# Kernel optimization log

Measured on AMD Instinct MI355X. Metric: run time of the kernel, lower is better.

The kernel has to match this reference:

```python
"""Two layers of a hybrid streaming encoder trunk (Griffin-style parallel gated merge of a
short gated-convolution mixer and a multi-scale causal pooling mixer, sandwich RMSNorm,
squared-ReLU MLP), run for two request groups that share the same weights.

Inputs:
  x_prompt   (BATCH, SEQ, D_MODEL)          first SEQ frames of BATCH new streams (positions 0..SEQ-1)
  x_sample   (DEC_BATCH, DEC_SEQ, D_MODEL)  next frames of DEC_BATCH running streams (positions PAST_LEN..)
  cache_conv (DEPTH, DEC_BATCH, CONV_W-1, D_CONV)    last 2 conv-input rows (C * v) per layer
  cache_pool (DEPTH, DEC_BATCH, POOL_HIST, D_POOL)   last 15 pooling-input rows per layer
  weights stacked with a leading DEPTH axis.
Outputs (tuple):
  y_prompt          (BATCH, SEQ, D_MODEL)
  y_sample          (DEC_BATCH, DEC_SEQ, D_MODEL)
  conv_state_prompt (DEPTH, BATCH, CONV_W-1, D_CONV)
  pool_state_prompt (DEPTH, BATCH, POOL_HIST, D_POOL)
  conv_state_sample (DEPTH, DEC_BATCH, CONV_W-1, D_CONV)
  pool_state_sample (DEPTH, DEC_BATCH, POOL_HIST, D_POOL)
"""
import jax, jax.numpy as jnp
from jax import lax

D_MODEL = 1024
BATCH = 1
SEQ = 16384
DEPTH = 2
DEC_BATCH = 8
DEC_SEQ = 16
PAST_LEN = 2048

D_CONV = D_MODEL
CONV_W = 3
D_POOL = D_MODEL
POOL_WINDOWS = (2, 4, 8, 16)
N_POOL_GROUPS = len(POOL_WINDOWS)
POOL_GROUP = D_POOL // N_POOL_GROUPS
POOL_HIST = max(POOL_WINDOWS) - 1
N_BRANCH = 2
D_FF = 4 * D_MODEL
D_IN = 3 * D_CONV + D_POOL + N_BRANCH * D_MODEL
EPS = 1e-6


def rms_norm(x, g):
    xf = x.astype(jnp.float32)
    y = xf * lax.rsqrt(jnp.mean(xf * xf, axis=-1, keepdims=True) + EPS)
    return (y * g.astype(jnp.float32)).astype(x.dtype)


def short_conv_branch(b, c, v, conv_state, conv_w):
    z = c * v
    zp = jnp.concatenate([conv_state.astype(z.dtype), z], axis=1)
    T = z.shape[1]
    y = conv_w[0] * zp[:, 0:T]
    for k in range(1, CONV_W):
        y = y + conv_w[k] * zp[:, k:k + T]
    return b * y, zp[:, -(CONV_W - 1):]


def pool_branch(p, pool_state, start, pool_w, pool_scale):
    T = p.shape[1]
    pp = jnp.concatenate([pool_state.astype(p.dtype), p], axis=1)
    ppf = pp.astype(jnp.float32)
    cs = jnp.pad(lax.cumsum(ppf, axis=1), ((0, 0), (1, 0), (0, 0)))
    pos = start + jnp.arange(T, dtype=jnp.int32)
    cur = ppf[:, POOL_HIST:]
    outs = []
    for gi, w in enumerate(POOL_WINDOWS):
        sl = slice(gi * POOL_GROUP, (gi + 1) * POOL_GROUP)
        hi = cs[:, POOL_HIST + 1:POOL_HIST + 1 + T, sl]
        lo = cs[:, POOL_HIST + 1 - w:POOL_HIST + 1 - w + T, sl]
        cnt = jnp.minimum(pos + 1, w).astype(jnp.float32)[None, :, None]
        outs.append((hi - lo) / cnt - cur[..., sl])
    d = jnp.stack(outs, axis=2).astype(p.dtype)
    y = jnp.einsum('btgc,gce->btge', d, pool_w).reshape(p.shape[0], T, D_POOL)
    return y * pool_scale, pp[:, -POOL_HIST:]


def trunk_layer(x, conv_state, pool_state, start, w_in, b_gate, conv_w, w_conv_out,
                pool_w, pool_scale, w_pool_out, w_o, g_mix_pre, g_mix_post,
                w_up, w_down, g_ffn_pre, g_ffn_post):
    h = rms_norm(x, g_mix_pre)
    proj = h @ w_in
    b, c, v, p, gates = jnp.split(
        proj, [D_CONV, 2 * D_CONV, 3 * D_CONV, 3 * D_CONV + D_POOL], axis=-1)
    gates = jax.nn.sigmoid(gates + b_gate)
    g_a, g_b = jnp.split(gates, N_BRANCH, axis=-1)
    ya, new_conv = short_conv_branch(b, c, v, conv_state, conv_w)
    yb, new_pool = pool_branch(p, pool_state, start, pool_w, pool_scale)
    merged = g_a * (ya @ w_conv_out) + g_b * (yb @ w_pool_out)
    x = x + rms_norm(merged @ w_o, g_mix_post)
    h = rms_norm(x, g_ffn_pre)
    f = jnp.square(jax.nn.relu(h @ w_up)) @ w_down
    x = x + rms_norm(f, g_ffn_post)
    return x, new_conv, new_pool


def run_trunk(x, conv_states, pool_states, start, w_in, b_gate, conv_w, w_conv_out,
              pool_w, pool_scale, w_pool_out, w_o, g_mix_pre, g_mix_post,
              w_up, w_down, g_ffn_pre, g_ffn_post):
    new_convs, new_pools = [], []
    for l in range(DEPTH):
        x, nc, npl = trunk_layer(
            x, conv_states[l], pool_states[l], start, w_in[l], b_gate[l], conv_w[l],
            w_conv_out[l], pool_w[l], pool_scale[l], w_pool_out[l], w_o[l],
            g_mix_pre[l], g_mix_post[l], w_up[l], w_down[l], g_ffn_pre[l], g_ffn_post[l])
        new_convs.append(nc)
        new_pools.append(npl)
    return x, jnp.stack(new_convs, axis=0), jnp.stack(new_pools, axis=0)


def setup_inputs(seed: int = 0) -> dict:
    key = jax.random.key(seed)
    ks = jax.random.split(key, 20)
    n = jax.random.normal
    f32 = jnp.float32
    return {
        "x_prompt": n(ks[0], (BATCH, SEQ, D_MODEL), f32),
        "x_sample": n(ks[1], (DEC_BATCH, DEC_SEQ, D_MODEL), f32),
        "cache_conv": n(ks[2], (DEPTH, DEC_BATCH, CONV_W - 1, D_CONV), f32),
        "cache_pool": n(ks[3], (DEPTH, DEC_BATCH, POOL_HIST, D_POOL), f32),
        "w_in": n(ks[4], (DEPTH, D_MODEL, D_IN), f32) * D_MODEL ** -0.5,
        "b_gate": n(ks[5], (DEPTH, N_BRANCH * D_MODEL), f32) * 0.1,
        "conv_w": n(ks[6], (DEPTH, CONV_W, D_CONV), f32) * CONV_W ** -0.5,
        "w_conv_out": n(ks[7], (DEPTH, D_CONV, D_MODEL), f32) * D_CONV ** -0.5,
        "pool_w": n(ks[8], (DEPTH, N_POOL_GROUPS, POOL_GROUP, POOL_GROUP), f32) * POOL_GROUP ** -0.5,
        "pool_scale": 1.0 + 0.1 * n(ks[9], (DEPTH, D_POOL), f32),
        "w_pool_out": n(ks[10], (DEPTH, D_POOL, D_MODEL), f32) * D_POOL ** -0.5,
        "w_o": n(ks[11], (DEPTH, D_MODEL, D_MODEL), f32) * D_MODEL ** -0.5,
        "g_mix_pre": 1.0 + 0.05 * n(ks[12], (DEPTH, D_MODEL), f32),
        "g_mix_post": 1.0 + 0.05 * n(ks[13], (DEPTH, D_MODEL), f32),
        "w_up": n(ks[14], (DEPTH, D_MODEL, D_FF), f32) * D_MODEL ** -0.5,
        "w_down": n(ks[15], (DEPTH, D_FF, D_MODEL), f32) * D_FF ** -0.5,
        "g_ffn_pre": 1.0 + 0.05 * n(ks[16], (DEPTH, D_MODEL), f32),
        "g_ffn_post": 1.0 + 0.05 * n(ks[17], (DEPTH, D_MODEL), f32),
    }


def reference(x_prompt, x_sample, cache_conv, cache_pool, w_in, b_gate, conv_w, w_conv_out,
              pool_w, pool_scale, w_pool_out, w_o, g_mix_pre, g_mix_post,
              w_up, w_down, g_ffn_pre, g_ffn_post):
    weights = (w_in, b_gate, conv_w, w_conv_out, pool_w, pool_scale, w_pool_out, w_o,
               g_mix_pre, g_mix_post, w_up, w_down, g_ffn_pre, g_ffn_post)
    zero_conv = jnp.zeros((DEPTH, x_prompt.shape[0], CONV_W - 1, D_CONV), x_prompt.dtype)
    zero_pool = jnp.zeros((DEPTH, x_prompt.shape[0], POOL_HIST, D_POOL), x_prompt.dtype)
    y_prompt, conv_state_prompt, pool_state_prompt = run_trunk(
        x_prompt, zero_conv, zero_pool, 0, *weights)
    y_sample, conv_state_sample, pool_state_sample = run_trunk(
        x_sample, cache_conv, cache_pool, PAST_LEN, *weights)
    return (y_prompt, y_sample, conv_state_prompt, pool_state_prompt,
            conv_state_sample, pool_state_sample)
```

## Files before the change

kernel.hip:

```cpp
#include <hip/hip_runtime.h>
#include <hip/hip_cooperative_groups.h>
#include <cstdio>
namespace cg = cooperative_groups;

#ifndef SKELETON
#define SKELETON 0
#endif
#ifndef STOP_AFTER
#define STOP_AFTER 99
#endif
#ifndef PROBE
#define PROBE 0
#ifndef STAGGER_TICKS
#define STAGGER_TICKS 350
#endif
#endif
#ifndef USE_CG_ONLY
#define USE_CG_ONLY 0
#endif

#define LAS __attribute__((address_space(3)))
typedef unsigned short bf16_t;
typedef short bf16x8 __attribute__((ext_vector_type(8)));
typedef float f32x4 __attribute__((ext_vector_type(4)));
typedef unsigned u32x4 __attribute__((ext_vector_type(4)));
typedef unsigned u32x2 __attribute__((ext_vector_type(2)));

constexpr int D = 1024, DIN = 6144, DFF = 4096, NL = 2;
constexpr int MP = 16384, MS = 128, MTOT = MP + MS, MPAD = MP;
constexpr int SEQ_S = 16, NB_S = 8, PAST = 2048;
constexpr int BM = 256, BK = 64, HALF = 128, HTB = HALF * BK * 2, STAGE_BYTES = 8 * HTB, NXCD = 8, WGM = 8;
constexpr int LDS_BYTES = STAGE_BYTES + 64;
constexpr float EPS = 1e-6f;

constexpr size_t SLOT = (size_t)MPAD * 1024 * 2;
constexpr size_t WS_WIN = 6 * SLOT;
constexpr size_t WIN_BYTES = (size_t)DIN * D * 2;
constexpr size_t WL_WC = 0, WL_WP = 2097152, WL_WO = 4194304, WL_POOL = 6291456, WL_UP = 6815744, WL_DOWN = 15204352, WL_BYTES = 23592960;
constexpr size_t WS_WL = WS_WIN + WIN_BYTES;
constexpr size_t WS_BAR = WS_WL + NL * WL_BYTES;
constexpr size_t WS_SM = WS_BAR + 16384;
constexpr size_t SM_PROJ = 0, SM_M1 = 3145728, SM_YACC = 3670016, SM_FACC = 4194304, SM_HS = 4718592, SM_YAS = 4980736, SM_DDS = 5242880, SM_YBS = 5505024, SM_MRG = 5767168, SM_US = 6029312, SM_BYTES = 7077888;
constexpr size_t WS_END = WS_SM + SM_BYTES;

constexpr size_t O_Y = 0, O_CSP = (size_t)MTOT * D, O_PSP = O_CSP + NL * 2 * D, O_CSS = O_PSP + NL * 15 * D, O_PSS = O_CSS + (size_t)NL * NB_S * 2 * D;

struct Params {
    const float* in[18];
    float* out;
    unsigned char* ws;
    int nsteps, pad;
};

__device__ __forceinline__ unsigned cvt_pk_bf16(float lo, float hi) { unsigned r; asm volatile("v_cvt_pk_bf16_f32 %0, %1, %2" : "=v"(r) : "v"(lo), "v"(hi)); return r; }
__device__ __forceinline__ float bf_lo(unsigned w) { return __uint_as_float(w << 16); }
__device__ __forceinline__ float bf_hi(unsigned w) { return __uint_as_float(w & 0xffff0000u); }
__device__ __forceinline__ void st8(bf16_t* p, f32x4 a, f32x4 b) {
    u32x4 w; w.x = cvt_pk_bf16(a[0], a[1]); w.y = cvt_pk_bf16(a[2], a[3]); w.z = cvt_pk_bf16(b[0], b[1]); w.w = cvt_pk_bf16(b[2], b[3]);
    *(u32x4*)p = w;
}
__device__ __forceinline__ void ld8(const bf16_t* p, f32x4& a, f32x4& b) {
    const u32x4 w = *(const u32x4*)p;
    a[0] = bf_lo(w.x); a[1] = bf_hi(w.x); a[2] = bf_lo(w.y); a[3] = bf_hi(w.y);
    b[0] = bf_lo(w.z); b[1] = bf_hi(w.z); b[2] = bf_lo(w.w); b[3] = bf_hi(w.w);
}
__device__ __forceinline__ float sigmoidf_(float x) { return 1.0f / (1.0f + __expf(-x)); }
__device__ __forceinline__ float wave_sum(float v) {
#pragma unroll
    for (int o = 1; o < 64; o <<= 1) v += __shfl_xor(v, o);
    return v;
}
#define LDS_WAIT() asm volatile("s_waitcnt lgkmcnt(0)" ::: "memory")

#define XB_TMO      128
#define XB_XCNT(j)  (256  + 64 * (j))
#define XB_XSUB(j)  (1280 + 64 * (j))
#define XB_XGEN(j)  (2304 + 64 * (j))
#define XB_TOP      3328
#define XB_TOPGEN   3392
#define XCD_BAR_WORDS 3456
#define XB_SPIN_CAP (1u << 18)
__device__ __forceinline__ unsigned xb_ld(unsigned* p)              { return __hip_atomic_load(p, __ATOMIC_RELAXED, __HIP_MEMORY_SCOPE_AGENT); }
__device__ __forceinline__ unsigned xb_add(unsigned* p, unsigned v) { return __hip_atomic_fetch_add(p, v, __ATOMIC_RELAXED, __HIP_MEMORY_SCOPE_AGENT); }
__device__ __forceinline__ unsigned xb_xcc_id() { return (unsigned)__builtin_amdgcn_s_getreg((3 << 11) | 20) & 0xFu; }
#define XB_SPIN(cond, bar) do { unsigned _sp = 0; while (cond) { __builtin_amdgcn_s_sleep(1); \
    if ((++_sp & 255u) == 0u) { if (xb_ld(&(bar)[XB_TMO])) break; if (_sp > XB_SPIN_CAP) { atomicAdd(&(bar)[XB_TMO], 1u); break; } } } } while (0)
struct XcdBarrier { unsigned* bar; unsigned x; volatile LAS unsigned* st; };
__device__ __forceinline__ XcdBarrier xcd_barrier_post(unsigned* bar, volatile LAS unsigned* st) {
    XcdBarrier b; b.bar = bar; b.x = xb_xcc_id(); b.st = st;
    if (threadIdx.x == 0) (void)xb_add(&bar[XB_XCNT(b.x)], 1u);
    return b;
}
__device__ __forceinline__ void xcd_barrier_complete(unsigned* bar, unsigned x, unsigned& nloc, unsigned& nx) {
    const unsigned G = gridDim.x * gridDim.y * gridDim.z;
    unsigned sum, cnt, mine, sp = 0u;
    for (;;) {
        sum = 0u; cnt = 0u; mine = 0u;
#pragma unroll
        for (unsigned j = 0; j < 16; ++j) { const unsigned c = xb_ld(&bar[XB_XCNT(j)]); sum += c; cnt += (c > 0u) ? 1u : 0u; mine = (j == x) ? c : mine; }
        if (sum == G) break;
        __builtin_amdgcn_s_sleep(1);
        if ((++sp & 255u) == 0u) { if (xb_ld(&bar[XB_TMO])) break; if (sp > XB_SPIN_CAP) { atomicAdd(&bar[XB_TMO], 1u); break; } }
    }
    nloc = mine > 0u ? mine : 1u; nx = cnt > 0u ? cnt : 1u;
}
__device__ __forceinline__ void xcd_barrier(const XcdBarrier& b) {
    asm volatile("s_waitcnt vmcnt(0)" ::: "memory");
    __syncthreads();
    if (threadIdx.x == 0) {
        unsigned* bar = b.bar;
        __builtin_amdgcn_s_waitcnt(0);
        unsigned nloc = b.st[0], nx = b.st[1];
        if (nloc == 0u) { xcd_barrier_complete(bar, b.x, nloc, nx); b.st[0] = nloc; b.st[1] = nx; }
        const unsigned old = xb_add(&bar[XB_XSUB(b.x)], 1u);
        const unsigned gen = old / nloc;
        if (old + 1u == (gen + 1u) * nloc) {
            __builtin_amdgcn_fence(__ATOMIC_RELEASE, "agent");
            asm volatile("s_waitcnt vmcnt(0)" ::: "memory");
            const unsigned og = xb_add(&bar[XB_TOP], 1u);
            const unsigned tg = og / nx;
            if (og + 1u == (tg + 1u) * nx) xb_add(&bar[XB_TOPGEN], 1u);
            else XB_SPIN(xb_ld(&bar[XB_TOPGEN]) == tg, bar);
            __builtin_amdgcn_fence(__ATOMIC_ACQUIRE, "agent");
            xb_add(&bar[XB_XGEN(b.x)], 1u);
            asm volatile("s_waitcnt vmcnt(0)" ::: "memory");
        } else {
            XB_SPIN(xb_ld(&bar[XB_XGEN(b.x)]) == gen, bar);
            __builtin_amdgcn_fence(__ATOMIC_ACQUIRE, "agent");
            asm volatile("s_waitcnt vmcnt(0)" ::: "memory");
        }
    }
    __syncthreads();
}

__device__ __forceinline__ int lds_byte(int r, int c) { const int st = (r >> 4) * 2 + (c >> 5), rr = r & 15, cc = c & 31, ob = rr * 64 + cc * 2; return st * 1024 + (ob ^ (((ob >> 9) & 1) << 5)); }
__device__ __forceinline__ void stage_rc(int b, int& R, int& C) { const int st = b / 1024, sb = b % 1024, swz = sb ^ (((sb >> 9) & 1) << 5); R = (st >> 1) * 16 + swz / 64; C = (st & 1) * 32 + (swz % 64) / 2; }
__device__ __forceinline__ int perm32(int rho) { const int n = rho >> 4, i = rho & 15; return 8 * (i >> 2) + 4 * n + (i & 3); }

struct Unit { int pm, pn; };
struct Gemm { const bf16_t* A; const bf16_t* Bt; int lda, ldb, K, nM, nN, a_pn_off; };
struct StaticOrder {
    int nM, nN, nwg, G, c;
    __device__ void init(int nM_, int nN_, int G_, int c_) { nM = nM_; nN = nN_; nwg = nM * nN; G = G_; c = c_; }
    __device__ bool next(int i, Unit& u) const {
        const long L = (long)i * G + c; if (L >= nwg) return false;
        int wgid = (int)L; { const int q = nwg / NXCD, r = nwg % NXCD, xcd = wgid % NXCD, off = wgid / NXCD; wgid = (xcd < r ? xcd * (q + 1) : r * (q + 1) + (xcd - r) * q) + off; }
        const int nig = WGM * nN, gid = wgid / nig, fm = gid * WGM, gsz = (nM - fm) < WGM ? (nM - fm) : WGM;
        u.pm = fm + ((wgid % nig) % gsz); u.pn = (wgid % nig) / gsz; return true;
    }
};

enum { E_PROJ = 0, E_SCALE = 1, E_GATE = 2, E_GATEADD = 3, E_PLAIN = 4, E_RELU2 = 5 };
struct Epi { int id, ldc; bf16_t* o0; const bf16_t* x0; const bf16_t* x1; const float* vec; unsigned char* ws; };

__device__ __forceinline__ void epilogue(const Epi& E, const f32x4 (&acc)[2][2][4][2], const Unit& u) {
    int tl = threadIdx.x; asm volatile("" : "+v"(tl));
    const int wv = tl >> 6, ln = tl & 63, wr = wv >> 2, wc = wv & 3, fr = ln & 15, fq = ln >> 4;
    if (E.id == 99) return;
    const int row0 = u.pm * BM + wr * 64 + fr;
    const int colw = wc * 32 + 8 * fq;
    if (E.id == E_PROJ) {
        if (u.pn >= 4 && u.pn < 12) {
            const int ch = (u.pn - 4) * 128 + colw;
#pragma unroll
            for (int ai = 0; ai < 2; ++ai)
#pragma unroll
                for (int m = 0; m < 4; ++m) {
                    const size_t r = (size_t)(row0 + ai * HALF + m * 16);
                    st8((bf16_t*)(E.ws + 2 * SLOT) + r * D + ch, acc[ai][0][m][0] * acc[ai][1][m][0], acc[ai][0][m][1] * acc[ai][1][m][1]);
                }
        } else if (u.pn >= 16) {
            const int gc0 = (u.pn - 16) * BM;
            bf16_t* O = (bf16_t*)(E.ws + (gc0 < D ? 4 : 5) * SLOT);
            const int oc0 = gc0 & (D - 1);
#pragma unroll
            for (int bj = 0; bj < 2; ++bj) {
                const f32x4 b0 = *(const f32x4*)(E.vec + gc0 + bj * HALF + colw), b1 = *(const f32x4*)(E.vec + gc0 + bj * HALF + colw + 4);
#pragma unroll
                for (int ai = 0; ai < 2; ++ai)
#pragma unroll
                    for (int m = 0; m < 4; ++m) {
                        const size_t r = (size_t)(row0 + ai * HALF + m * 16);
                        f32x4 v0 = acc[ai][bj][m][0] + b0, v1 = acc[ai][bj][m][1] + b1;
#pragma unroll
                        for (int j = 0; j < 4; ++j) { v0[j] = sigmoidf_(v0[j]); v1[j] = sigmoidf_(v1[j]); }
                        st8(O + r * D + oc0 + bj * HALF + colw, v0, v1);
                    }
            }
        } else {
            bf16_t* O = (bf16_t*)(E.ws + (u.pn < 4 ? 1 : 3) * SLOT);
            const int oc0 = (u.pn & 3) * BM;
#pragma unroll
            for (int ai = 0; ai < 2; ++ai)
#pragma unroll
                for (int m = 0; m < 4; ++m) {
                    const size_t r = (size_t)(row0 + ai * HALF + m * 16);
#pragma unroll
                    for (int bj = 0; bj < 2; ++bj) st8(O + r * D + oc0 + bj * HALF + colw, acc[ai][bj][m][0], acc[ai][bj][m][1]);
                }
        }
        return;
    }
    const int col0 = u.pn * BM + colw;
    if (E.id == E_SCALE) {
#pragma unroll
        for (int bj = 0; bj < 2; ++bj) {
            const f32x4 s0 = *(const f32x4*)(E.vec + col0 + bj * HALF), s1 = *(const f32x4*)(E.vec + col0 + bj * HALF + 4);
#pragma unroll
            for (int ai = 0; ai < 2; ++ai)
#pragma unroll
                for (int m = 0; m < 4; ++m) {
                    const size_t r = (size_t)(row0 + ai * HALF + m * 16);
                    st8(E.o0 + r * E.ldc + col0 + bj * HALF, acc[ai][bj][m][0] * s0, acc[ai][bj][m][1] * s1);
                }
        }
    } else if (E.id == E_GATE) {
#pragma unroll
        for (int ai = 0; ai < 2; ++ai)
#pragma unroll
            for (int m = 0; m < 4; ++m) {
                const size_t r = (size_t)(row0 + ai * HALF + m * 16);
#pragma unroll
                for (int bj = 0; bj < 2; ++bj) {
                    f32x4 g0, g1; ld8(E.x0 + r * D + col0 + bj * HALF, g0, g1);
                    st8(E.o0 + r * E.ldc + col0 + bj * HALF, acc[ai][bj][m][0] * g0, acc[ai][bj][m][1] * g1);
                }
                if (m == 3) asm volatile("" ::: "memory");
            }
    } else if (E.id == E_GATEADD) {
#pragma unroll
        for (int ai = 0; ai < 2; ++ai)
#pragma unroll
            for (int m = 0; m < 4; ++m) {
                const size_t r = (size_t)(row0 + ai * HALF + m * 16);
#pragma unroll
                for (int bj = 0; bj < 2; ++bj) {
                    f32x4 g0, g1, a0, a1; ld8(E.x0 + r * D + col0 + bj * HALF, g0, g1); ld8(E.x1 + r * D + col0 + bj * HALF, a0, a1);
                    st8(E.o0 + r * E.ldc + col0 + bj * HALF, a0 + acc[ai][bj][m][0] * g0, a1 + acc[ai][bj][m][1] * g1);
                }
                if (m & 1) asm volatile("" ::: "memory");
            }
    } else if (E.id == E_RELU2) {
#pragma unroll
        for (int ai = 0; ai < 2; ++ai)
#pragma unroll
            for (int m = 0; m < 4; ++m) {
                const size_t r = (size_t)(row0 + ai * HALF + m * 16);
#pragma unroll
                for (int bj = 0; bj < 2; ++bj) {
                    f32x4 v0 = acc[ai][bj][m][0], v1 = acc[ai][bj][m][1];
#pragma unroll
                    for (int j = 0; j < 4; ++j) { const float a = fmaxf(v0[j], 0.f), b = fmaxf(v1[j], 0.f); v0[j] = a * a; v1[j] = b * b; }
                    st8(E.o0 + r * E.ldc + col0 + bj * HALF, v0, v1);
                }
            }
    } else {
#pragma unroll
        for (int ai = 0; ai < 2; ++ai)
#pragma unroll
            for (int m = 0; m < 4; ++m) {
                const size_t r = (size_t)(row0 + ai * HALF + m * 16);
#pragma unroll
                for (int bj = 0; bj < 2; ++bj) st8(E.o0 + r * E.ldc + col0 + bj * HALF, acc[ai][bj][m][0], acc[ai][bj][m][1]);
            }
    }
}

__device__ __forceinline__ void gemm_phase(LAS unsigned char* lds, const Gemm g, const StaticOrder& S, const Epi& E) {
    const int tid = threadIdx.x, wid = __builtin_amdgcn_readfirstlane(tid >> 6), lane = tid & 63, wr = wid >> 2, wc = wid & 3, fr = lane & 15, fq = lane >> 4;
    const int nt = g.K / BK;
    unsigned voffA[2], voffB[2];
#pragma unroll
    for (int i = 0; i < 2; ++i) { int R, C; stage_rc(tid * 16 + i * 8192, R, C); const int Rb = (R & ~31) + perm32(R & 31);
        voffA[i] = (unsigned)(R * g.lda + C) * 2u; voffB[i] = (unsigned)(Rb * g.ldb + C) * 2u; }
    const size_t kstep = (size_t)(BK * 2);
    const size_t hstepA = (size_t)HALF * g.lda * 2, hstepB = (size_t)HALF * g.ldb * 2;
    const size_t tstepA = 2 * hstepA, tstepB = 2 * hstepB;
    const size_t pnoffA = (size_t)g.a_pn_off * 2;
    const unsigned ldsw = (unsigned)wid * 1024u;
    const int aoff = lds_byte(wr * 64 + fr, fq * 8), boff = lds_byte(wc * 32 + fr, fq * 8);
#define PG8_SA(b, h) (((b) * 2 + (h)) * HTB)
#define PG8_SB(b, h) ((4 + (b) * 2 + (h)) * HTB)
#define PG8_STAGE(bufoff, gbase, voff) do { _Pragma("unroll") for (int _i = 0; _i < 2; ++_i) \
        __builtin_amdgcn_global_load_lds((const unsigned*)((const char*)(gbase) + (voff)[_i]), (LAS unsigned*)(lds + (bufoff) + ldsw + _i * 8192), 16, 0, 0); } while (0)
#define PG8_LDA(dst, b, h) do { _Pragma("unroll") for (int m = 0; m < 4; ++m) _Pragma("unroll") for (int k = 0; k < 2; ++k) dst[m][k] = *(const LAS bf16x8*)(lds + PG8_SA(b, h) + aoff + m * 2048 + k * 1024); } while (0)
#define PG8_LDB(dst, b, h) do { _Pragma("unroll") for (int n = 0; n < 2; ++n) _Pragma("unroll") for (int k = 0; k < 2; ++k) dst[n][k] = *(const LAS bf16x8*)(lds + PG8_SB(b, h) + boff + n * 2048 + k * 1024); } while (0)
#define PG8_MMA(ai, bj, At, Bt) do { __builtin_amdgcn_s_setprio(1); _Pragma("unroll") for (int m = 0; m < 4; ++m) _Pragma("unroll") for (int n = 0; n < 2; ++n) _Pragma("unroll") for (int k = 0; k < 2; ++k) \
        acc[ai][bj][m][n] = __builtin_amdgcn_mfma_f32_16x16x32_bf16(Bt[n][k], At[m][k], acc[ai][bj][m][n], 0, 0, 0); __builtin_amdgcn_s_setprio(0); } while (0)
#define PG8_WAIT_V(n) asm volatile("s_waitcnt vmcnt(" #n ")" ::: "memory")
#define PG8_WAIT_L(n) asm volatile("s_waitcnt lgkmcnt(" #n ")" ::: "memory")
#define PG8_BAR __builtin_amdgcn_s_barrier()
#define PG8_SCHED __builtin_amdgcn_sched_barrier(0)
    Unit cur, nxt; int ui = 0;
    if (!S.next(0, cur)) return;
    f32x4 acc[2][2][4][2];
#pragma unroll
    for (int a = 0; a < 2; ++a)
#pragma unroll
        for (int b = 0; b < 2; ++b)
#pragma unroll
            for (int m = 0; m < 4; ++m)
#pragma unroll
                for (int n = 0; n < 2; ++n) acc[a][b][m][n] = (f32x4){0.f, 0.f, 0.f, 0.f};
    bf16x8 At[4][2], B0[2][2], B1[2][2];
    const char* cA = (const char*)g.A + (size_t)cur.pm * tstepA + (size_t)cur.pn * pnoffA; const char* cB = (const char*)g.Bt + (size_t)cur.pn * tstepB;
    PG8_STAGE(PG8_SB(0, 0), cB, voffB); PG8_STAGE(PG8_SA(0, 0), cA, voffA); PG8_STAGE(PG8_SB(0, 1), cB + hstepB, voffB); PG8_STAGE(PG8_SA(0, 1), cA + hstepA, voffA);
    if (wr == 1) PG8_BAR;
    PG8_WAIT_V(4); PG8_BAR;
    PG8_STAGE(PG8_SB(1, 0), cB + kstep, voffB); PG8_STAGE(PG8_SA(1, 0), cA + kstep, voffA); PG8_STAGE(PG8_SB(1, 1), cB + hstepB + kstep, voffB);
    PG8_WAIT_V(6); PG8_BAR;
    for (;;) {
        const bool has_next = S.next(ui + 1, nxt);
        const char* nA = has_next ? (const char*)g.A + (size_t)nxt.pm * tstepA + (size_t)nxt.pn * pnoffA : cA; const char* nB = has_next ? (const char*)g.Bt + (size_t)nxt.pn * tstepB : cB;
        for (int t = 0; t < nt; t += 2) {
            const bool last = (t == nt - 2);
            const char* a1 = cA + (size_t)(t + 1) * kstep;
            const char* a2 = last ? nA : cA + (size_t)(t + 2) * kstep; const char* b2 = last ? nB : cB + (size_t)(t + 2) * kstep;
            const char* a3 = a2 + kstep; const char* b3 = b2 + kstep;
            PG8_LDB(B0, 0, 0); PG8_SCHED; PG8_LDA(At, 0, 0); PG8_STAGE(PG8_SA(1, 1), a1 + hstepA, voffA);
            PG8_WAIT_L(8); PG8_BAR; PG8_WAIT_L(0); PG8_MMA(0, 0, At, B0); PG8_BAR; PG8_SCHED;
            PG8_LDB(B1, 0, 1); PG8_STAGE(PG8_SB(0, 0), b2, voffB);
            PG8_BAR; PG8_WAIT_L(0); PG8_MMA(0, 1, At, B1); PG8_BAR;
            PG8_LDA(At, 0, 1); PG8_STAGE(PG8_SA(0, 0), a2, voffA);
            PG8_BAR; PG8_WAIT_L(0); PG8_MMA(1, 0, At, B0); PG8_BAR; PG8_SCHED;
            PG8_STAGE(PG8_SB(0, 1), b2 + hstepB, voffB);
            PG8_WAIT_V(6); PG8_BAR; PG8_MMA(1, 1, At, B1); PG8_BAR;
            PG8_LDB(B0, 1, 0); PG8_SCHED; PG8_LDA(At, 1, 0); PG8_STAGE(PG8_SA(0, 1), a2 + hstepA, voffA);
            PG8_WAIT_L(8); PG8_BAR; PG8_WAIT_L(0); PG8_MMA(0, 0, At, B0); PG8_BAR; PG8_SCHED;
            PG8_LDB(B1, 1, 1); PG8_STAGE(PG8_SB(1, 0), b3, voffB);
            PG8_BAR; PG8_WAIT_L(0); PG8_MMA(0, 1, At, B1); PG8_BAR;
            PG8_LDA(At, 1, 1); PG8_STAGE(PG8_SA(1, 0), a3, voffA);
            PG8_BAR; PG8_WAIT_L(0); PG8_MMA(1, 0, At, B0); PG8_BAR; PG8_SCHED;
            PG8_STAGE(PG8_SB(1, 1), b3 + hstepB, voffB);
            PG8_WAIT_V(6); PG8_BAR; PG8_MMA(1, 1, At, B1); PG8_BAR;
        }
        epilogue(E, acc, cur);
        if (!has_next) break;
#pragma unroll
        for (int a = 0; a < 2; ++a)
#pragma unroll
            for (int b = 0; b < 2; ++b)
#pragma unroll
                for (int m = 0; m < 4; ++m)
#pragma unroll
                    for (int n = 0; n < 2; ++n) acc[a][b][m][n] = (f32x4){0.f, 0.f, 0.f, 0.f};
        cur = nxt; cA = nA; cB = nB; ++ui;
    }
    PG8_WAIT_V(0);
    if (wr == 0) PG8_BAR;
    PG8_BAR;
#undef PG8_SA
#undef PG8_SB
#undef PG8_STAGE
#undef PG8_LDA
#undef PG8_LDB
#undef PG8_MMA
#undef PG8_WAIT_V
#undef PG8_WAIT_L
#undef PG8_BAR
#undef PG8_SCHED
}

__device__ __forceinline__ int win_dst_row(int n0) {
    if (n0 < D || n0 >= 3 * D) return n0;
    const int isv = n0 >= 2 * D, ch = n0 - (isv ? 2 * D : D);
    return D + (ch >> 7) * 256 + isv * 128 + (ch & 127);
}
__device__ __forceinline__ void transpose_item(const float* W, int K, int N, bf16_t* WT, int wperm, LAS float* scr, int item, int lane) {
    const int nblk = N / 32, kb = item / nblk, nb = item % nblk, k0 = 64 * kb, n0 = 32 * nb;
#pragma unroll 8
    for (int i = 0; i < 32; ++i) { const int kk = 2 * i + (lane >> 5); scr[kk * 33 + (lane & 31)] = W[(size_t)(k0 + kk) * N + n0 + (lane & 31)]; }
    LDS_WAIT(); asm volatile("" ::: "memory");
    const int c = lane & 7;
    const int drow0 = wperm ? win_dst_row(n0) : n0;
#pragma unroll
    for (int j = 0; j < 4; ++j) { const int n = (lane >> 3) + 8 * j; const LAS float* s = scr + (8 * c) * 33 + n;
        u32x4 o; o.x = cvt_pk_bf16(s[0 * 33], s[1 * 33]); o.y = cvt_pk_bf16(s[2 * 33], s[3 * 33]); o.z = cvt_pk_bf16(s[4 * 33], s[5 * 33]); o.w = cvt_pk_bf16(s[6 * 33], s[7 * 33]);
        *(u32x4*)(WT + (size_t)(drow0 + n) * K + k0 + 8 * c) = o; }
    LDS_WAIT(); asm volatile("" ::: "memory");
}
__device__ __forceinline__ void transpose_matrix(const float* W, int K, int N, bf16_t* WT, int wperm, LAS float* scr, int gw, int NGW, int lane, int& off) {
    const int nitems = (K / 64) * (N / 32);
    int start = gw - (off % NGW); if (start < 0) start += NGW;
    for (int it = start; it < nitems; it += NGW) transpose_item(W, K, N, WT, wperm, scr, it, lane);
    off += nitems;
}

enum { SE_F32 = 0, SE_SCALE = 1, SE_GATE = 2, SE_GATEADD = 3, SE_RELU2 = 4 };
struct SkGemm { int emode, lda, ldb, ldc, nCB, K, cbPerGrp, grpK, nKS; const bf16_t* A; const bf16_t* Bt; void* C; const float* projs; const float* vec; float* m1; };
__device__ __forceinline__ void skinny_gemm(LAS unsigned char* lds, const SkGemm& g, int task0, int tstride) {
    int tl = threadIdx.x; asm volatile("" : "+v"(tl));
    const int lane = tl & 63, wid = tl >> 6, fr = lane & 15, fq = lane >> 4;
    const int kw = g.K >> 3, nks = kw >> 5;
    for (int t = task0; t < g.nCB * g.nKS; t += tstride) {
        const int cb = t % g.nCB, ksl = t / g.nCB;
        const int kB = ksl * g.K + wid * kw, kA = kB + (cb / g.cbPerGrp) * g.grpK;
        f32x4 acc[8][2];
#pragma unroll
        for (int rb = 0; rb < 8; ++rb) { acc[rb][0] = (f32x4){0.f, 0.f, 0.f, 0.f}; acc[rb][1] = acc[rb][0]; }
        const bf16_t* bp = g.Bt + (size_t)(cb * 32 + fr) * g.ldb + kB + fq * 8;
        const bf16_t* ap = g.A + (size_t)fr * g.lda + kA + fq * 8;
        for (int ks = 0; ks < nks; ks += 2) {
            const bool two = ks + 1 < nks;
            bf16x8 a0[8], a1[8], b00, b01, b10, b11;
            b00 = *(const bf16x8*)(bp + ks * 32); b01 = *(const bf16x8*)(bp + (size_t)16 * g.ldb + ks * 32);
#pragma unroll
            for (int rb = 0; rb < 8; ++rb) a0[rb] = *(const bf16x8*)(ap + (size_t)rb * 16 * g.lda + ks * 32);
            if (two) {
                b10 = *(const bf16x8*)(bp + ks * 32 + 32); b11 = *(const bf16x8*)(bp + (size_t)16 * g.ldb + ks * 32 + 32);
#pragma unroll
                for (int rb = 0; rb < 8; ++rb) a1[rb] = *(const bf16x8*)(ap + (size_t)rb * 16 * g.lda + ks * 32 + 32);
            }
#pragma unroll
            for (int rb = 0; rb < 8; ++rb) {
                acc[rb][0] = __builtin_amdgcn_mfma_f32_16x16x32_bf16(b00, a0[rb], acc[rb][0], 0, 0, 0);
                acc[rb][1] = __builtin_amdgcn_mfma_f32_16x16x32_bf16(b01, a0[rb], acc[rb][1], 0, 0, 0);
            }
            if (two) {
#pragma unroll
                for (int rb = 0; rb < 8; ++rb) {
                    acc[rb][0] = __builtin_amdgcn_mfma_f32_16x16x32_bf16(b10, a1[rb], acc[rb][0], 0, 0, 0);
                    acc[rb][1] = __builtin_amdgcn_mfma_f32_16x16x32_bf16(b11, a1[rb], acc[rb][1], 0, 0, 0);
                }
            }
        }
#pragma unroll
        for (int rb = 0; rb < 8; ++rb)
#pragma unroll
            for (int c2 = 0; c2 < 2; ++c2) *(LAS f32x4*)(lds + wid * 16384 + ((rb * 2 + c2) * 64 + lane) * 16) = acc[rb][c2];
        __syncthreads();
#pragma unroll
        for (int h = 0; h < 2; ++h) {
            const int q = tl + h * 512, i = q >> 6, ls = q & 63;
            f32x4 v = *(const LAS f32x4*)(lds + q * 16);
#pragma unroll
            for (int w = 1; w < 8; ++w) v += *(const LAS f32x4*)(lds + w * 16384 + q * 16);
            const int row = (i >> 1) * 16 + (ls & 15), col = cb * 32 + (i & 1) * 16 + 4 * (ls >> 4);
            if (g.emode == SE_F32) *(f32x4*)((float*)g.C + (size_t)ksl * 128 * g.ldc + (size_t)row * g.ldc + col) = v;
            else if (g.emode == SE_GATE || g.emode == SE_GATEADD) {
                const int go = g.emode == SE_GATE ? 0 : D;
                f32x4 gt = *(const f32x4*)(g.projs + (size_t)row * DIN + 4 * D + go + col) + *(const f32x4*)(g.vec + go + col);
#pragma unroll
                for (int j = 0; j < 4; ++j) gt[j] = sigmoidf_(gt[j]);
                if (g.emode == SE_GATE) *(f32x4*)(g.m1 + (size_t)row * D + col) = gt * v;
                else { const f32x4 o = *(const f32x4*)(g.m1 + (size_t)row * D + col) + gt * v;
                    u32x2 w2; w2.x = cvt_pk_bf16(o[0], o[1]); w2.y = cvt_pk_bf16(o[2], o[3]); *(u32x2*)((bf16_t*)g.C + (size_t)row * g.ldc + col) = w2; }
            } else {
                f32x4 o;
                if (g.emode == SE_SCALE) o = v * *(const f32x4*)(g.vec + col);
                else {
#pragma unroll
                    for (int j = 0; j < 4; ++j) { const float u = fmaxf(v[j], 0.f); o[j] = u * u; }
                }
                u32x2 w2; w2.x = cvt_pk_bf16(o[0], o[1]); w2.y = cvt_pk_bf16(o[2], o[3]); *(u32x2*)((bf16_t*)g.C + (size_t)row * g.ldc + col) = w2;
            }
        }
        __syncthreads();
    }
}

__global__ void __launch_bounds__(512, 2) fwd_megakernel(Params p) {
    extern __shared__ __attribute__((aligned(16))) unsigned char shm[];
    LAS unsigned char* lds = (LAS unsigned char*)shm;
    cg::grid_group grid = cg::this_grid();
    const int tid = threadIdx.x;
    const int G = (int)gridDim.x, NGW = G * 8;
    unsigned char* ws = p.ws;
    bf16_t* S0 = (bf16_t*)(ws + 0 * SLOT); bf16_t* S1 = (bf16_t*)(ws + 1 * SLOT); bf16_t* S2 = (bf16_t*)(ws + 2 * SLOT);
    bf16_t* S3 = (bf16_t*)(ws + 3 * SLOT); bf16_t* S5 = (bf16_t*)(ws + 5 * SLOT);
    bf16_t* WIN = (bf16_t*)(ws + WS_WIN);
    unsigned char* sm = ws + WS_SM;
    float* PROJS = (float*)(sm + SM_PROJ); float* M1S = (float*)(sm + SM_M1);
    bf16_t* HS = (bf16_t*)(sm + SM_HS); bf16_t* YAS = (bf16_t*)(sm + SM_YAS); bf16_t* DDS = (bf16_t*)(sm + SM_DDS);
    bf16_t* YBS = (bf16_t*)(sm + SM_YBS); bf16_t* MRGS = (bf16_t*)(sm + SM_MRG); bf16_t* US = (bf16_t*)(sm + SM_US);
    float* X = p.out + O_Y;

    volatile LAS unsigned* xbst = (volatile LAS unsigned*)(lds + STAGE_BYTES);
    if (tid == 0) { xbst[0] = 0u; xbst[1] = 0u; xbst[2] = 0u; xbst[3] = 0u; }
    __syncthreads();
    XcdBarrier xb = xcd_barrier_post((unsigned*)(ws + WS_BAR), xbst);
#define GRID_BAR() xcd_barrier(xb)

    {
        const int lane = tid & 63, wid = tid >> 6, gw = (int)blockIdx.x * 8 + wid;
        LAS float* scr = (LAS float*)(lds + wid * 16384);
        int off = 0;
        transpose_matrix(p.in[4], D, DIN, WIN, 1, scr, gw, NGW, lane, off);
        for (int l = 0; l < NL; ++l) {
            unsigned char* wl = ws + WS_WL + (size_t)l * WL_BYTES;
            transpose_matrix(p.in[7] + (size_t)l * D * D, D, D, (bf16_t*)(wl + WL_WC), 0, scr, gw, NGW, lane, off);
            transpose_matrix(p.in[10] + (size_t)l * D * D, D, D, (bf16_t*)(wl + WL_WP), 0, scr, gw, NGW, lane, off);
            transpose_matrix(p.in[11] + (size_t)l * D * D, D, D, (bf16_t*)(wl + WL_WO), 0, scr, gw, NGW, lane, off);
            for (int gi = 0; gi < 4; ++gi)
                transpose_matrix(p.in[8] + (size_t)l * 4 * 65536 + (size_t)gi * 65536, 256, 256, (bf16_t*)(wl + WL_POOL) + (size_t)gi * 65536, 0, scr, gw, NGW, lane, off);
            transpose_matrix(p.in[14] + (size_t)l * D * DFF, D, DFF, (bf16_t*)(wl + WL_UP), 0, scr, gw, NGW, lane, off);
            transpose_matrix(p.in[15] + (size_t)l * DFF * D, DFF, D, (bf16_t*)(wl + WL_DOWN), 0, scr, gw, NGW, lane, off);
        }
        const float* gpre = p.in[12];
        f32x4 gv[4];
#pragma unroll
        for (int j = 0; j < 4; ++j) gv[j] = *(const f32x4*)(gpre + lane * 4 + 256 * j);
        for (int r = gw; r < MTOT; r += NGW) {
            const float* xr = r < MP ? p.in[0] + (size_t)r * D : p.in[1] + (size_t)(r - MP) * D;
            bf16_t* hr = r < MP ? S0 + (size_t)r * D : HS + (size_t)(r - MP) * D;
            f32x4 v[4]; float s = 0.f;
#pragma unroll
            for (int j = 0; j < 4; ++j) { v[j] = *(const f32x4*)(xr + lane * 4 + 256 * j); s += (v[j][0] * v[j][0] + v[j][1] * v[j][1]) + (v[j][2] * v[j][2] + v[j][3] * v[j][3]); }
            const float rs = rsqrtf(wave_sum(s) * (1.f / D) + EPS);
#pragma unroll
            for (int j = 0; j < 4; ++j) { u32x2 o; o.x = cvt_pk_bf16(v[j][0] * rs * gv[j][0], v[j][1] * rs * gv[j][1]); o.y = cvt_pk_bf16(v[j][2] * rs * gv[j][2], v[j][3] * rs * gv[j][3]);
                *(u32x2*)(hr + lane * 4 + 256 * j) = o; }
        }
    }
    grid.sync();

    for (int step = 0; step < p.nsteps; ++step) {
        const int l = step / 10, ph = step - l * 10;
        int tid_s = threadIdx.x; asm volatile("" : "+v"(tid_s));
        const int lane = tid_s & 63, wid = tid_s >> 6, gw = (int)blockIdx.x * 8 + wid;
        unsigned char* wl = ws + WS_WL + (size_t)l * WL_BYTES;
        const float* bgate = p.in[5] + (size_t)l * 2 * D;
        Gemm g{S0, WIN, D, D, D, MP / BM, D / BM, 0};
        Epi E{E_PLAIN, D, S1, nullptr, nullptr, nullptr, ws};
        SkGemm sk{SE_F32, D, D, D, D / 32, D, 1 << 20, 0, 1, HS, WIN, PROJS, PROJS, bgate, M1S};
        bool is_gemm = true;
        switch (ph) {
        case 0:
            g.nN = DIN / BM; E.id = E_PROJ; E.vec = bgate;
            sk.ldc = DIN; sk.nCB = DIN / 32; sk.C = PROJS; break;
        case 2:
            g.Bt = (const bf16_t*)(wl + WL_POOL); g.ldb = 256; g.K = 256; g.nN = 4; g.a_pn_off = 256;
            E.id = E_SCALE; E.o0 = S2; E.vec = p.in[9] + (size_t)l * D;
            sk.emode = SE_SCALE; sk.A = DDS; sk.Bt = g.Bt; sk.ldb = 256; sk.K = 256; sk.cbPerGrp = 8; sk.grpK = 256; sk.C = YBS; sk.vec = E.vec; break;
        case 3:
            g.A = S1; g.Bt = (const bf16_t*)(wl + WL_WC); E.id = E_GATE; E.o0 = S3; E.x0 = (const bf16_t*)(ws + 4 * SLOT);
            sk.emode = SE_GATE; sk.A = YAS; sk.Bt = g.Bt; break;
        case 4:
            g.A = S2; g.Bt = (const bf16_t*)(wl + WL_WP); E.id = E_GATEADD; E.o0 = S0; E.x0 = S5; E.x1 = S3;
            sk.emode = SE_GATEADD; sk.A = YBS; sk.Bt = g.Bt; sk.C = MRGS; break;
        case 5:
            g.Bt = (const bf16_t*)(wl + WL_WO);
            sk.A = MRGS; sk.Bt = g.Bt; sk.K = 256; sk.nKS = 4; break;
        case 7:
            g.Bt = (const bf16_t*)(wl + WL_UP); g.nN = DFF / BM; E.id = E_RELU2; E.ldc = DFF;
            sk.emode = SE_RELU2; sk.Bt = g.Bt; sk.ldc = DFF; sk.nCB = DFF / 32; sk.C = US; break;
        case 8:
            g.A = S1; g.Bt = (const bf16_t*)(wl + WL_DOWN); g.lda = DFF; g.ldb = DFF; g.K = DFF; E.o0 = S5;
            sk.A = US; sk.lda = DFF; sk.Bt = g.Bt; sk.ldb = DFF; sk.K = D; sk.nKS = 4; break;
        default: is_gemm = false; break;
        }
        if (is_gemm) {
            skinny_gemm(lds, sk, (int)blockIdx.x, G);
            StaticOrder S; S.init(g.nM, g.nN, G, (int)blockIdx.x);
            gemm_phase(lds, g, S, E);
        } else if (ph == 1) {
            const float* cw = p.in[6] + (size_t)l * 3 * D;
            const float* cconv = p.in[2] + (size_t)l * NB_S * 2 * D;
            const float* cpool = p.in[3] + (size_t)l * NB_S * 15 * D;
            float* o_csp = p.out + O_CSP + (size_t)l * 2 * D;
            float* o_psp = p.out + O_PSP + (size_t)l * 15 * D;
            float* o_css = p.out + O_CSS + (size_t)l * NB_S * 2 * D;
            float* o_pss = p.out + O_PSS + (size_t)l * NB_S * 15 * D;
            constexpr int NSMP = MS / 2 * 4;
            constexpr int NSLOW = NSMP + 16 / 2 * 4;
            constexpr int NFAST = ((MP / 16 - 1) * 4 + 1) / 2;
            for (int it = gw; it < NSLOW + NFAST; it += NGW) {
                if (it < NSLOW) {
                    const int gi = it & 3, ch = gi * 256 + (lane & 31) * 8, w = 2 << gi;
                    const f32x4 w0a = *(const f32x4*)(cw + ch), w0b = *(const f32x4*)(cw + ch + 4);
                    const f32x4 w1a = *(const f32x4*)(cw + D + ch), w1b = *(const f32x4*)(cw + D + ch + 4);
                    const f32x4 w2a = *(const f32x4*)(cw + 2 * D + ch), w2b = *(const f32x4*)(cw + 2 * D + ch + 4);
                    const f32x4 zero4 = (f32x4){0.f, 0.f, 0.f, 0.f};
                    if (it < NSMP) {
                        const int rs = (it >> 2) * 2 + (lane >> 5), sb = rs >> 4, t = rs & 15;
                        const int cc = D + (ch >> 7) * 256 + (ch & 127);
                        const float* pr = PROJS + (size_t)rs * DIN;
                        const f32x4 b0 = *(const f32x4*)(pr + ch), b1 = *(const f32x4*)(pr + ch + 4);
                        const f32x4 z0a = *(const f32x4*)(pr + cc) * *(const f32x4*)(pr + cc + 128), z0b = *(const f32x4*)(pr + cc + 4) * *(const f32x4*)(pr + cc + 132);
                        const f32x4 p0a = *(const f32x4*)(pr + 3 * D + ch), p0b = *(const f32x4*)(pr + 3 * D + ch + 4);
                        f32x4 z1a, z1b, z2a, z2b;
                        if (t >= 1) { const float* q = pr - DIN; z1a = *(const f32x4*)(q + cc) * *(const f32x4*)(q + cc + 128); z1b = *(const f32x4*)(q + cc + 4) * *(const f32x4*)(q + cc + 132); }
                        else { const float* q = cconv + ((size_t)sb * 2 + 1) * D + ch; z1a = *(const f32x4*)q; z1b = *(const f32x4*)(q + 4); }
                        if (t >= 2) { const float* q = pr - 2 * DIN; z2a = *(const f32x4*)(q + cc) * *(const f32x4*)(q + cc + 128); z2b = *(const f32x4*)(q + cc + 4) * *(const f32x4*)(q + cc + 132); }
                        else { const float* q = cconv + ((size_t)sb * 2 + t) * D + ch; z2a = *(const f32x4*)q; z2b = *(const f32x4*)(q + 4); }
                        f32x4 sa = p0a, sb2 = p0b;
                        for (int i = 1; i < w; ++i) {
                            const float* q = (t - i >= 0) ? pr - (size_t)i * DIN + 3 * D + ch : cpool + ((size_t)sb * 15 + (15 + t - i)) * D + ch;
                            sa += *(const f32x4*)q; sb2 += *(const f32x4*)(q + 4);
                        }
                        const float ic = 1.0f / (float)w;
                        st8(YAS + (size_t)rs * D + ch, b0 * (w0a * z2a + w1a * z1a + w2a * z0a), b1 * (w0b * z2b + w1b * z1b + w2b * z0b));
                        st8(DDS + (size_t)rs * D + ch, sa * ic - p0a, sb2 * ic - p0b);
                        if (t >= SEQ_S - 2) { float* o = o_css + ((size_t)sb * 2 + (t - (SEQ_S - 2))) * D + ch; *(f32x4*)o = z0a; *(f32x4*)(o + 4) = z0b; }
                        if (t >= 1) { float* o = o_pss + ((size_t)sb * 15 + (t - 1)) * D + ch; *(f32x4*)o = p0a; *(f32x4*)(o + 4) = p0b; }
                    } else {
                        const int r = ((it - NSMP) >> 2) * 2 + (lane >> 5), t = r;
                        f32x4 b0, b1, z0a, z0b, z1a = zero4, z1b = zero4, z2a = zero4, z2b = zero4, p0a, p0b;
                        ld8(S1 + (size_t)r * D + ch, b0, b1);
                        ld8(S2 + (size_t)r * D + ch, z0a, z0b);
                        ld8(S3 + (size_t)r * D + ch, p0a, p0b);
                        if (t >= 1) ld8(S2 + (size_t)(r - 1) * D + ch, z1a, z1b);
                        if (t >= 2) ld8(S2 + (size_t)(r - 2) * D + ch, z2a, z2b);
                        f32x4 sa = p0a, sb2 = p0b;
                        for (int i = 1; i < w; ++i) if (t - i >= 0) { f32x4 qa, qb; ld8(S3 + (size_t)(r - i) * D + ch, qa, qb); sa += qa; sb2 += qb; }
                        const int cnt = t + 1 < w ? t + 1 : w;
                        const float ic = 1.0f / (float)cnt;
                        st8(S1 + (size_t)r * D + ch, b0 * (w0a * z2a + w1a * z1a + w2a * z0a), b1 * (w0b * z2b + w1b * z1b + w2b * z0b));
                        st8(S0 + (size_t)r * D + ch, sa * ic - p0a, sb2 * ic - p0b);
                    }
                } else {
                    const int hi = (it - NSLOW) * 2 + (lane >> 5);
                    if (hi < (MP / 16 - 1) * 4) {
                        const int gi = hi & 3, r0 = ((hi >> 2) + 1) * 16, ch = gi * 256 + (lane & 31) * 8, w = 2 << gi;
                        const float ic = 1.0f / (float)w;
                        const f32x4 w0a = *(const f32x4*)(cw + ch), w0b = *(const f32x4*)(cw + ch + 4);
                        const f32x4 w1a = *(const f32x4*)(cw + D + ch), w1b = *(const f32x4*)(cw + D + ch + 4);
                        const f32x4 w2a = *(const f32x4*)(cw + 2 * D + ch), w2b = *(const f32x4*)(cw + 2 * D + ch + 4);
                        f32x4 z1a, z1b, z2a, z2b;
                        ld8(S2 + (size_t)(r0 - 1) * D + ch, z1a, z1b);
                        ld8(S2 + (size_t)(r0 - 2) * D + ch, z2a, z2b);
                        f32x4 sa = (f32x4){0.f, 0.f, 0.f, 0.f}, sb2 = sa;
                        for (int i = 1; i < w; ++i) { f32x4 qa, qb; ld8(S3 + (size_t)(r0 - i) * D + ch, qa, qb); sa += qa; sb2 += qb; }
#pragma unroll 4
                        for (int k = 0; k < 16; ++k) {
                            const size_t ro = (size_t)(r0 + k) * D + ch;
                            f32x4 b0, b1, z0a, z0b, p0a, p0b, oa, ob;
                            ld8(S1 + ro, b0, b1);
                            ld8(S2 + ro, z0a, z0b);
                            ld8(S3 + ro, p0a, p0b);
                            ld8(S3 + ro - (size_t)(w - 1) * D, oa, ob);
                            sa += p0a; sb2 += p0b;
                            st8(S1 + ro, b0 * (w0a * z2a + w1a * z1a + w2a * z0a), b1 * (w0b * z2b + w1b * z1b + w2b * z0b));
                            st8(S0 + ro, sa * ic - p0a, sb2 * ic - p0b);
                            sa -= oa; sb2 -= ob;
                            z2a = z1a; z2b = z1b; z1a = z0a; z1b = z0b;
                            const int t = r0 + k;
                            if (t >= MP - 2) { float* o = o_csp + (size_t)(t - (MP - 2)) * D + ch; *(f32x4*)o = z0a; *(f32x4*)(o + 4) = z0b; }
                            if (t >= MP - 15) { float* o = o_psp + (size_t)(t - (MP - 15)) * D + ch; *(f32x4*)o = p0a; *(f32x4*)(o + 4) = p0b; }
                        }
                    }
                }
            }
            if (l + 1 < NL) {
                LAS float* scr = (LAS float*)(lds + wid * 16384);
                int off = 0;
                transpose_matrix(p.in[4] + (size_t)(l + 1) * D * DIN, D, DIN, WIN, 1, scr, gw, NGW, lane, off);
            }
        } else {
            const int half = ph == 6 ? 0 : 1;
            const bf16_t* Y = half == 0 ? S1 : S5;
            const float* gpost = (half == 0 ? p.in[13] : p.in[17]) + (size_t)l * D;
            const float* gnext = half == 0 ? p.in[16] + (size_t)l * D : p.in[12] + (size_t)(l + 1 < NL ? l + 1 : l) * D;
            const bool from_input = (l == 0 && half == 0);
            f32x4 gp[4], gn[4];
#pragma unroll
            for (int j = 0; j < 4; ++j) { gp[j] = *(const f32x4*)(gpost + lane * 4 + 256 * j); gn[j] = *(const f32x4*)(gnext + lane * 4 + 256 * j); }
            for (int r = gw; r < MTOT; r += NGW) {
                const float* xr = from_input ? (r < MP ? p.in[0] + (size_t)r * D : p.in[1] + (size_t)(r - MP) * D) : X + (size_t)r * D;
                bf16_t* hr = r < MP ? S0 + (size_t)r * D : HS + (size_t)(r - MP) * D;
                f32x4 xv[4], yv[4]; float s = 0.f;
#pragma unroll
                for (int j = 0; j < 4; ++j) {
                    xv[j] = *(const f32x4*)(xr + lane * 4 + 256 * j);
                    if (r < MP) {
                        const u32x2 wv = *(const u32x2*)(Y + (size_t)r * D + lane * 4 + 256 * j);
                        yv[j][0] = bf_lo(wv.x); yv[j][1] = bf_hi(wv.x); yv[j][2] = bf_lo(wv.y); yv[j][3] = bf_hi(wv.y);
                    } else { const float* q = PROJS + (size_t)(r - MP) * D + lane * 4 + 256 * j;
                        yv[j] = (*(const f32x4*)q + *(const f32x4*)(q + MS * D)) + (*(const f32x4*)(q + 2 * MS * D) + *(const f32x4*)(q + 3 * MS * D)); }
                    s += (yv[j][0] * yv[j][0] + yv[j][1] * yv[j][1]) + (yv[j][2] * yv[j][2] + yv[j][3] * yv[j][3]);
                }
                const float rs = rsqrtf(wave_sum(s) * (1.f / D) + EPS);
                float s2 = 0.f;
#pragma unroll
                for (int j = 0; j < 4; ++j) { xv[j] = xv[j] + yv[j] * rs * gp[j]; s2 += (xv[j][0] * xv[j][0] + xv[j][1] * xv[j][1]) + (xv[j][2] * xv[j][2] + xv[j][3] * xv[j][3]);
                    *(f32x4*)(X + (size_t)r * D + lane * 4 + 256 * j) = xv[j]; }
                const float rs2 = rsqrtf(wave_sum(s2) * (1.f / D) + EPS);
#pragma unroll
                for (int j = 0; j < 4; ++j) { u32x2 o; o.x = cvt_pk_bf16(xv[j][0] * rs2 * gn[j][0], xv[j][1] * rs2 * gn[j][1]); o.y = cvt_pk_bf16(xv[j][2] * rs2 * gn[j][2], xv[j][3] * rs2 * gn[j][3]);
                    *(u32x2*)(hr + lane * 4 + 256 * j) = o; }
            }
        }
        if (step + 1 < p.nsteps) GRID_BAR();
    }
}

extern "C" void kernel_launch(void* const* d_in, const int* in_sizes, int n_in, void* d_out, int out_size, void* d_ws, size_t ws_size, hipStream_t stream) {
    static int grid = 0;
    if (grid == 0) {
        if (n_in != 18 || ws_size < WS_END) { fprintf(stderr, "kernel_launch: unexpected n_in %d or ws_size %zu (< %zu)\n", n_in, ws_size, (size_t)WS_END); grid = -1; return; }
        int dev = 0, cus = 0, per_cu = 0;
        hipGetDevice(&dev);
        hipDeviceGetAttribute(&cus, hipDeviceAttributeMultiprocessorCount, dev);
        if (hipFuncSetAttribute((const void*)fwd_megakernel, hipFuncAttributeMaxDynamicSharedMemorySize, LDS_BYTES) != hipSuccess) { fprintf(stderr, "kernel_launch: hipFuncSetAttribute failed\n"); grid = -1; return; }
        if (hipOccupancyMaxActiveBlocksPerMultiprocessor(&per_cu, (const void*)fwd_megakernel, 512, LDS_BYTES) != hipSuccess || per_cu < 1) { fprintf(stderr, "kernel_launch: occupancy query failed (%d)\n", per_cu); grid = -1; return; }
        grid = cus * per_cu;
    }
    if (grid < 0) return;
    (void)hipMemsetAsync((unsigned char*)d_ws + WS_BAR, 0, 16384, stream);
    Params p{};
    for (int i = 0; i < 18; ++i) p.in[i] = (const float*)d_in[i];
    p.out = (float*)d_out; p.ws = (unsigned char*)d_ws; p.nsteps = NL * 10; p.pad = PROBE;
    void* args[] = {&p};
    hipError_t e = hipLaunchCooperativeKernel((const void*)fwd_megakernel, dim3(grid), dim3(512), args, LDS_BYTES, stream);
    if (e != hipSuccess) fprintf(stderr, "cooperative launch failed: %s (grid %d)\n", hipGetErrorString(e), grid);
}
```

Measured before the change: 1.637 ms.

## Replace grid barrier with per-row-tile dependency counters and tile-local work assignment

```diff
diff --git a/kernel.hip b/kernel.hip
--- a/kernel.hip
+++ b/kernel.hip
@@ -39,8 +39,9 @@
 constexpr size_t WL_WC = 0, WL_WP = 2097152, WL_WO = 4194304, WL_POOL = 6291456, WL_UP = 6815744, WL_DOWN = 15204352, WL_BYTES = 23592960;
 constexpr size_t WS_WL = WS_WIN + WIN_BYTES;
 constexpr size_t WS_BAR = WS_WL + NL * WL_BYTES;
-constexpr size_t WS_SM = WS_BAR + 16384;
-constexpr size_t SM_PROJ = 0, SM_M1 = 3145728, SM_YACC = 3670016, SM_FACC = 4194304, SM_HS = 4718592, SM_YAS = 4980736, SM_DDS = 5242880, SM_YBS = 5505024, SM_MRG = 5767168, SM_US = 6029312, SM_BYTES = 7077888;
+constexpr size_t CTL_BYTES = 49152, CTL_TCNT = 16384, CTL_GCNT = 32768, CTL_SCNT = 36864;
+constexpr size_t WS_SM = WS_BAR + CTL_BYTES;
+constexpr size_t SM_PROJ = 0, SM_M1 = 3145728, SM_HS = 3670016, SM_YAS = 3932160, SM_DDS = 4194304, SM_YBS = 4456448, SM_MRG = 4718592, SM_US = 4980736, SM_BYTES = 6029312;
 constexpr size_t WS_END = WS_SM + SM_BYTES;
 
 constexpr size_t O_Y = 0, O_CSP = (size_t)MTOT * D, O_PSP = O_CSP + NL * 2 * D, O_CSS = O_PSP + NL * 15 * D, O_PSS = O_CSS + (size_t)NL * NB_S * 2 * D;
@@ -55,9 +56,11 @@
 __device__ __forceinline__ unsigned cvt_pk_bf16(float lo, float hi) { unsigned r; asm volatile("v_cvt_pk_bf16_f32 %0, %1, %2" : "=v"(r) : "v"(lo), "v"(hi)); return r; }
 __device__ __forceinline__ float bf_lo(unsigned w) { return __uint_as_float(w << 16); }
 __device__ __forceinline__ float bf_hi(unsigned w) { return __uint_as_float(w & 0xffff0000u); }
+__device__ __forceinline__ void st16_wt(void* p, u32x4 w) { asm volatile("global_store_dwordx4 %0, %1, off sc1\n\ts_nop 1" :: "v"(p), "v"(w) : "memory"); }
+__device__ __forceinline__ void st8_wt(void* p, u32x2 w) { asm volatile("global_store_dwordx2 %0, %1, off sc1\n\ts_nop 1" :: "v"(p), "v"(w) : "memory"); }
 __device__ __forceinline__ void st8(bf16_t* p, f32x4 a, f32x4 b) {
     u32x4 w; w.x = cvt_pk_bf16(a[0], a[1]); w.y = cvt_pk_bf16(a[2], a[3]); w.z = cvt_pk_bf16(b[0], b[1]); w.w = cvt_pk_bf16(b[2], b[3]);
-    *(u32x4*)p = w;
+    st16_wt(p, w);
 }
 __device__ __forceinline__ void ld8(const bf16_t* p, f32x4& a, f32x4& b) {
     const u32x4 w = *(const u32x4*)p;
@@ -138,7 +141,7 @@
 __device__ __forceinline__ int perm32(int rho) { const int n = rho >> 4, i = rho & 15; return 8 * (i >> 2) + 4 * n + (i & 3); }
 
 struct Unit { int pm, pn; };
-struct Gemm { const bf16_t* A; const bf16_t* Bt; int lda, ldb, K, nM, nN, a_pn_off; };
+struct Gemm { const bf16_t* A; const bf16_t* Bt; int lda, ldb, K, nM, nN, a_pn_off, a_wrap_shift; size_t a_wrap_stride; };
 struct StaticOrder {
     int nM, nN, nwg, G, c;
     __device__ void init(int nM_, int nN_, int G_, int c_) { nM = nM_; nN = nN_; nwg = nM * nN; G = G_; c = c_; }
@@ -241,6 +244,7 @@
                 if (m & 1) asm volatile("" ::: "memory");
             }
     } else if (E.id == E_RELU2) {
+        bf16_t* O = (bf16_t*)(E.ws + (size_t)(1 + (u.pn >> 2)) * SLOT) + (u.pn & 3) * BM + colw;
 #pragma unroll
         for (int ai = 0; ai < 2; ++ai)
 #pragma unroll
@@ -251,7 +255,7 @@
                     f32x4 v0 = acc[ai][bj][m][0], v1 = acc[ai][bj][m][1];
 #pragma unroll
                     for (int j = 0; j < 4; ++j) { const float a = fmaxf(v0[j], 0.f), b = fmaxf(v1[j], 0.f); v0[j] = a * a; v1[j] = b * b; }
-                    st8(E.o0 + r * E.ldc + col0 + bj * HALF, v0, v1);
+                    st8(O + r * D + bj * HALF, v0, v1);
                 }
             }
     } else {
@@ -277,6 +281,8 @@
     const size_t hstepA = (size_t)HALF * g.lda * 2, hstepB = (size_t)HALF * g.ldb * 2;
     const size_t tstepA = 2 * hstepA, tstepB = 2 * hstepB;
     const size_t pnoffA = (size_t)g.a_pn_off * 2;
+    const int wsh = g.a_wrap_shift, wmask = (1 << wsh) - 1; const size_t wstride = g.a_wrap_stride;
+#define PG8_AOFF(t) ((size_t)((t) >> wsh) * wstride + (size_t)((t) & wmask) * kstep)
     const unsigned ldsw = (unsigned)wid * 1024u;
     const int aoff = lds_byte(wr * 64 + fr, fq * 8), boff = lds_byte(wc * 32 + fr, fq * 8);
 #define PG8_SA(b, h) (((b) * 2 + (h)) * HTB)
@@ -314,9 +320,9 @@
         const char* nA = has_next ? (const char*)g.A + (size_t)nxt.pm * tstepA + (size_t)nxt.pn * pnoffA : cA; const char* nB = has_next ? (const char*)g.Bt + (size_t)nxt.pn * tstepB : cB;
         for (int t = 0; t < nt; t += 2) {
             const bool last = (t == nt - 2);
-            const char* a1 = cA + (size_t)(t + 1) * kstep;
-            const char* a2 = last ? nA : cA + (size_t)(t + 2) * kstep; const char* b2 = last ? nB : cB + (size_t)(t + 2) * kstep;
-            const char* a3 = a2 + kstep; const char* b3 = b2 + kstep;
+            const char* a1 = cA + PG8_AOFF(t + 1);
+            const char* a2 = last ? nA : cA + PG8_AOFF(t + 2); const char* b2 = last ? nB : cB + (size_t)(t + 2) * kstep;
+            const char* a3 = last ? nA + kstep : cA + PG8_AOFF(t + 3); const char* b3 = b2 + kstep;
             PG8_LDB(B0, 0, 0); PG8_SCHED; PG8_LDA(At, 0, 0); PG8_STAGE(PG8_SA(1, 1), a1 + hstepA, voffA);
             PG8_WAIT_L(8); PG8_BAR; PG8_WAIT_L(0); PG8_MMA(0, 0, At, B0); PG8_BAR; PG8_SCHED;
             PG8_LDB(B1, 0, 1); PG8_STAGE(PG8_SB(0, 0), b2, voffB);
@@ -349,6 +355,7 @@
     PG8_WAIT_V(0);
     if (wr == 0) PG8_BAR;
     PG8_BAR;
+#undef PG8_AOFF
 #undef PG8_SA
 #undef PG8_SB
 #undef PG8_STAGE
@@ -376,7 +383,7 @@
 #pragma unroll
     for (int j = 0; j < 4; ++j) { const int n = (lane >> 3) + 8 * j; const LAS float* s = scr + (8 * c) * 33 + n;
         u32x4 o; o.x = cvt_pk_bf16(s[0 * 33], s[1 * 33]); o.y = cvt_pk_bf16(s[2 * 33], s[3 * 33]); o.z = cvt_pk_bf16(s[4 * 33], s[5 * 33]); o.w = cvt_pk_bf16(s[6 * 33], s[7 * 33]);
-        *(u32x4*)(WT + (size_t)(drow0 + n) * K + k0 + 8 * c) = o; }
+        st16_wt(WT + (size_t)(drow0 + n) * K + k0 + 8 * c, o); }
     LDS_WAIT(); asm volatile("" ::: "memory");
 }
 __device__ __forceinline__ void transpose_matrix(const float* W, int K, int N, bf16_t* WT, int wperm, LAS float* scr, int gw, int NGW, int lane, int& off) {
@@ -436,15 +443,15 @@
 #pragma unroll
             for (int w = 1; w < 8; ++w) v += *(const LAS f32x4*)(lds + w * 16384 + q * 16);
             const int row = (i >> 1) * 16 + (ls & 15), col = cb * 32 + (i & 1) * 16 + 4 * (ls >> 4);
-            if (g.emode == SE_F32) *(f32x4*)((float*)g.C + (size_t)ksl * 128 * g.ldc + (size_t)row * g.ldc + col) = v;
+            if (g.emode == SE_F32) st16_wt((float*)g.C + (size_t)ksl * 128 * g.ldc + (size_t)row * g.ldc + col, __builtin_bit_cast(u32x4, v));
             else if (g.emode == SE_GATE || g.emode == SE_GATEADD) {
                 const int go = g.emode == SE_GATE ? 0 : D;
                 f32x4 gt = *(const f32x4*)(g.projs + (size_t)row * DIN + 4 * D + go + col) + *(const f32x4*)(g.vec + go + col);
 #pragma unroll
                 for (int j = 0; j < 4; ++j) gt[j] = sigmoidf_(gt[j]);
-                if (g.emode == SE_GATE) *(f32x4*)(g.m1 + (size_t)row * D + col) = gt * v;
+                if (g.emode == SE_GATE) st16_wt(g.m1 + (size_t)row * D + col, __builtin_bit_cast(u32x4, gt * v));
                 else { const f32x4 o = *(const f32x4*)(g.m1 + (size_t)row * D + col) + gt * v;
-                    u32x2 w2; w2.x = cvt_pk_bf16(o[0], o[1]); w2.y = cvt_pk_bf16(o[2], o[3]); *(u32x2*)((bf16_t*)g.C + (size_t)row * g.ldc + col) = w2; }
+                    u32x2 w2; w2.x = cvt_pk_bf16(o[0], o[1]); w2.y = cvt_pk_bf16(o[2], o[3]); st8_wt((bf16_t*)g.C + (size_t)row * g.ldc + col, w2); }
             } else {
                 f32x4 o;
                 if (g.emode == SE_SCALE) o = v * *(const f32x4*)(g.vec + col);
@@ -452,11 +459,36 @@
 #pragma unroll
                     for (int j = 0; j < 4; ++j) { const float u = fmaxf(v[j], 0.f); o[j] = u * u; }
                 }
-                u32x2 w2; w2.x = cvt_pk_bf16(o[0], o[1]); w2.y = cvt_pk_bf16(o[2], o[3]); *(u32x2*)((bf16_t*)g.C + (size_t)row * g.ldc + col) = w2;
+                u32x2 w2; w2.x = cvt_pk_bf16(o[0], o[1]); w2.y = cvt_pk_bf16(o[2], o[3]); st8_wt((bf16_t*)g.C + (size_t)row * g.ldc + col, w2);
             }
         }
         __syncthreads();
     }
+}
+
+#define SPIN_UNTIL(cond, tmo) do { unsigned _sp = 0; while (!(cond)) { __builtin_amdgcn_s_sleep(1); if (++_sp > (1u << 21)) { atomicAdd((tmo), 1u); break; } } } while (0)
+__device__ __forceinline__ int sample_blocks(int ph) { return ph == 0 ? 192 : ph == 1 ? 256 : ph <= 4 ? 32 : 128; }
+__device__ __forceinline__ void step_sync(unsigned char* ctl, int pm, int k) {
+    asm volatile("s_waitcnt vmcnt(0)" ::: "memory");
+    __syncthreads();
+    if (threadIdx.x == 0) {
+        unsigned* tcnt = (unsigned*)(ctl + CTL_TCNT); unsigned* gcnt = (unsigned*)(ctl + CTL_GCNT); unsigned* scnt = (unsigned*)(ctl + CTL_SCNT); unsigned* tmo = (unsigned*)(ctl) + XB_TMO;
+        const int b = (int)blockIdx.x, ph = k % 10, nph = (k + 1) % 10;
+        if (b < sample_blocks(ph)) (void)xb_add(scnt + 64 * k, 1u);
+        if (k == 0) (void)xb_add(gcnt, 1u);
+        if (k == 9) (void)xb_add(gcnt + 64, 1u);
+        (void)xb_add(tcnt + 64 * pm, 1u);
+        const unsigned target = 4u * (unsigned)(k + 1);
+        SPIN_UNTIL(xb_ld(tcnt + 64 * pm) >= target, tmo);
+        if (nph == 1 && pm > 0) SPIN_UNTIL(xb_ld(tcnt + 64 * (pm - 1)) >= target, tmo);
+        if (nph == 2 && pm < 63) SPIN_UNTIL(xb_ld(tcnt + 64 * (pm + 1)) >= target, tmo);
+        if (b < sample_blocks(nph)) SPIN_UNTIL(xb_ld(scnt + 64 * k) >= (unsigned)sample_blocks(ph), tmo);
+        if (k + 1 == 9) SPIN_UNTIL(xb_ld(gcnt) >= 256u, tmo);
+        if (k + 1 == 10) SPIN_UNTIL(xb_ld(gcnt + 64) >= 256u, tmo);
+        __builtin_amdgcn_fence(__ATOMIC_ACQUIRE, "agent");
+        asm volatile("s_waitcnt vmcnt(0)" ::: "memory");
+    }
+    __syncthreads();
 }
 
 __global__ void __launch_bounds__(512, 2) fwd_megakernel(Params p) {
@@ -475,12 +507,8 @@
     bf16_t* YBS = (bf16_t*)(sm + SM_YBS); bf16_t* MRGS = (bf16_t*)(sm + SM_MRG); bf16_t* US = (bf16_t*)(sm + SM_US);
     float* X = p.out + O_Y;
 
-    volatile LAS unsigned* xbst = (volatile LAS unsigned*)(lds + STAGE_BYTES);
-    if (tid == 0) { xbst[0] = 0u; xbst[1] = 0u; xbst[2] = 0u; xbst[3] = 0u; }
-    __syncthreads();
-    XcdBarrier xb = xcd_barrier_post((unsigned*)(ws + WS_BAR), xbst);
-#define GRID_BAR() xcd_barrier(xb)
-
+    const int bc = (int)blockIdx.x, pm_t = 8 * (bc & 7) + ((bc >> 3) & 7), mem_t = bc >> 6;
+    if (G != 256) return;
     {
         const int lane = tid & 63, wid = tid >> 6, gw = (int)blockIdx.x * 8 + wid;
         LAS float* scr = (LAS float*)(lds + wid * 16384);
@@ -520,7 +548,7 @@
         const int lane = tid_s & 63, wid = tid_s >> 6, gw = (int)blockIdx.x * 8 + wid;
         unsigned char* wl = ws + WS_WL + (size_t)l * WL_BYTES;
         const float* bgate = p.in[5] + (size_t)l * 2 * D;
-        Gemm g{S0, WIN, D, D, D, MP / BM, D / BM, 0};
+        Gemm g{S0, WIN, D, D, D, MP / BM, D / BM, 0, 30, 0};
         Epi E{E_PLAIN, D, S1, nullptr, nullptr, nullptr, ws};
         SkGemm sk{SE_F32, D, D, D, D / 32, D, 1 << 20, 0, 1, HS, WIN, PROJS, PROJS, bgate, M1S};
         bool is_gemm = true;
@@ -539,13 +567,13 @@
             g.A = S2; g.Bt = (const bf16_t*)(wl + WL_WP); E.id = E_GATEADD; E.o0 = S0; E.x0 = S5; E.x1 = S3;
             sk.emode = SE_GATEADD; sk.A = YBS; sk.Bt = g.Bt; sk.C = MRGS; break;
         case 5:
-            g.Bt = (const bf16_t*)(wl + WL_WO);
+            g.Bt = (const bf16_t*)(wl + WL_WO); E.o0 = S5;
             sk.A = MRGS; sk.Bt = g.Bt; sk.K = 256; sk.nKS = 4; break;
         case 7:
             g.Bt = (const bf16_t*)(wl + WL_UP); g.nN = DFF / BM; E.id = E_RELU2; E.ldc = DFF;
             sk.emode = SE_RELU2; sk.Bt = g.Bt; sk.ldc = DFF; sk.nCB = DFF / 32; sk.C = US; break;
         case 8:
-            g.A = S1; g.Bt = (const bf16_t*)(wl + WL_DOWN); g.lda = DFF; g.ldb = DFF; g.K = DFF; E.o0 = S5;
+            g.A = S1; g.Bt = (const bf16_t*)(wl + WL_DOWN); g.ldb = DFF; g.K = DFF; g.a_wrap_shift = 4; g.a_wrap_stride = SLOT; E.o0 = S5;
             sk.A = US; sk.lda = DFF; sk.Bt = g.Bt; sk.ldb = DFF; sk.K = D; sk.nKS = 4; break;
         default: is_gemm = false; break;
         }
@@ -561,101 +589,79 @@
             float* o_psp = p.out + O_PSP + (size_t)l * 15 * D;
             float* o_css = p.out + O_CSS + (size_t)l * NB_S * 2 * D;
             float* o_pss = p.out + O_PSS + (size_t)l * NB_S * 15 * D;
-            constexpr int NSMP = MS / 2 * 4;
-            constexpr int NSLOW = NSMP + 16 / 2 * 4;
-            constexpr int NFAST = ((MP / 16 - 1) * 4 + 1) / 2;
-            for (int it = gw; it < NSLOW + NFAST; it += NGW) {
-                if (it < NSLOW) {
-                    const int gi = it & 3, ch = gi * 256 + (lane & 31) * 8, w = 2 << gi;
-                    const f32x4 w0a = *(const f32x4*)(cw + ch), w0b = *(const f32x4*)(cw + ch + 4);
-                    const f32x4 w1a = *(const f32x4*)(cw + D + ch), w1b = *(const f32x4*)(cw + D + ch + 4);
-                    const f32x4 w2a = *(const f32x4*)(cw + 2 * D + ch), w2b = *(const f32x4*)(cw + 2 * D + ch + 4);
-                    const f32x4 zero4 = (f32x4){0.f, 0.f, 0.f, 0.f};
-                    if (it < NSMP) {
-                        const int rs = (it >> 2) * 2 + (lane >> 5), sb = rs >> 4, t = rs & 15;
-                        const int cc = D + (ch >> 7) * 256 + (ch & 127);
-                        const float* pr = PROJS + (size_t)rs * DIN;
-                        const f32x4 b0 = *(const f32x4*)(pr + ch), b1 = *(const f32x4*)(pr + ch + 4);
-                        const f32x4 z0a = *(const f32x4*)(pr + cc) * *(const f32x4*)(pr + cc + 128), z0b = *(const f32x4*)(pr + cc + 4) * *(const f32x4*)(pr + cc + 132);
-                        const f32x4 p0a = *(const f32x4*)(pr + 3 * D + ch), p0b = *(const f32x4*)(pr + 3 * D + ch + 4);
-                        f32x4 z1a, z1b, z2a, z2b;
-                        if (t >= 1) { const float* q = pr - DIN; z1a = *(const f32x4*)(q + cc) * *(const f32x4*)(q + cc + 128); z1b = *(const f32x4*)(q + cc + 4) * *(const f32x4*)(q + cc + 132); }
-                        else { const float* q = cconv + ((size_t)sb * 2 + 1) * D + ch; z1a = *(const f32x4*)q; z1b = *(const f32x4*)(q + 4); }
-                        if (t >= 2) { const float* q = pr - 2 * DIN; z2a = *(const f32x4*)(q + cc) * *(const f32x4*)(q + cc + 128); z2b = *(const f32x4*)(q + cc + 4) * *(const f32x4*)(q + cc + 132); }
-                        else { const float* q = cconv + ((size_t)sb * 2 + t) * D + ch; z2a = *(const f32x4*)q; z2b = *(const f32x4*)(q + 4); }
-                        f32x4 sa = p0a, sb2 = p0b;
-                        for (int i = 1; i < w; ++i) {
-                            const float* q = (t - i >= 0) ? pr - (size_t)i * DIN + 3 * D + ch : cpool + ((size_t)sb * 15 + (15 + t - i)) * D + ch;
-                            sa += *(const f32x4*)q; sb2 += *(const f32x4*)(q + 4);
-                        }
-                        const float ic = 1.0f / (float)w;
-                        st8(YAS + (size_t)rs * D + ch, b0 * (w0a * z2a + w1a * z1a + w2a * z0a), b1 * (w0b * z2b + w1b * z1b + w2b * z0b));
-                        st8(DDS + (size_t)rs * D + ch, sa * ic - p0a, sb2 * ic - p0b);
-                        if (t >= SEQ_S - 2) { float* o = o_css + ((size_t)sb * 2 + (t - (SEQ_S - 2))) * D + ch; *(f32x4*)o = z0a; *(f32x4*)(o + 4) = z0b; }
-                        if (t >= 1) { float* o = o_pss + ((size_t)sb * 15 + (t - 1)) * D + ch; *(f32x4*)o = p0a; *(f32x4*)(o + 4) = p0b; }
-                    } else {
-                        const int r = ((it - NSMP) >> 2) * 2 + (lane >> 5), t = r;
-                        f32x4 b0, b1, z0a, z0b, z1a = zero4, z1b = zero4, z2a = zero4, z2b = zero4, p0a, p0b;
-                        ld8(S1 + (size_t)r * D + ch, b0, b1);
-                        ld8(S2 + (size_t)r * D + ch, z0a, z0b);
-                        ld8(S3 + (size_t)r * D + ch, p0a, p0b);
-                        if (t >= 1) ld8(S2 + (size_t)(r - 1) * D + ch, z1a, z1b);
-                        if (t >= 2) ld8(S2 + (size_t)(r - 2) * D + ch, z2a, z2b);
-                        f32x4 sa = p0a, sb2 = p0b;
-                        for (int i = 1; i < w; ++i) if (t - i >= 0) { f32x4 qa, qb; ld8(S3 + (size_t)(r - i) * D + ch, qa, qb); sa += qa; sb2 += qb; }
-                        const int cnt = t + 1 < w ? t + 1 : w;
-                        const float ic = 1.0f / (float)cnt;
-                        st8(S1 + (size_t)r * D + ch, b0 * (w0a * z2a + w1a * z1a + w2a * z0a), b1 * (w0b * z2b + w1b * z1b + w2b * z0b));
-                        st8(S0 + (size_t)r * D + ch, sa * ic - p0a, sb2 * ic - p0b);
-                    }
-                } else {
-                    const int hi = (it - NSLOW) * 2 + (lane >> 5);
-                    if (hi < (MP / 16 - 1) * 4) {
-                        const int gi = hi & 3, r0 = ((hi >> 2) + 1) * 16, ch = gi * 256 + (lane & 31) * 8, w = 2 << gi;
-                        const float ic = 1.0f / (float)w;
-                        const f32x4 w0a = *(const f32x4*)(cw + ch), w0b = *(const f32x4*)(cw + ch + 4);
-                        const f32x4 w1a = *(const f32x4*)(cw + D + ch), w1b = *(const f32x4*)(cw + D + ch + 4);
-                        const f32x4 w2a = *(const f32x4*)(cw + 2 * D + ch), w2b = *(const f32x4*)(cw + 2 * D + ch + 4);
-                        f32x4 z1a, z1b, z2a, z2b;
-                        ld8(S2 + (size_t)(r0 - 1) * D + ch, z1a, z1b);
-                        ld8(S2 + (size_t)(r0 - 2) * D + ch, z2a, z2b);
-                        f32x4 sa = (f32x4){0.f, 0.f, 0.f, 0.f}, sb2 = sa;
-                        for (int i = 1; i < w; ++i) { f32x4 qa, qb; ld8(S3 + (size_t)(r0 - i) * D + ch, qa, qb); sa += qa; sb2 += qb; }
+            const f32x4 zero4 = (f32x4){0.f, 0.f, 0.f, 0.f};
+            {
+                const int hi = wid * 2 + (lane >> 5);
+                const int gi = hi & 3, r0 = pm_t * 256 + (mem_t * 4 + (hi >> 2)) * 16, ch = gi * 256 + (lane & 31) * 8, w = 2 << gi;
+                const bool head = (r0 == 0);
+                const float ic = 1.0f / (float)w;
+                const f32x4 w0a = *(const f32x4*)(cw + ch), w0b = *(const f32x4*)(cw + ch + 4);
+                const f32x4 w1a = *(const f32x4*)(cw + D + ch), w1b = *(const f32x4*)(cw + D + ch + 4);
+                const f32x4 w2a = *(const f32x4*)(cw + 2 * D + ch), w2b = *(const f32x4*)(cw + 2 * D + ch + 4);
+                f32x4 z1a = zero4, z1b = zero4, z2a = zero4, z2b = zero4, sa = zero4, sb2 = zero4;
+                if (!head) {
+                    ld8(S2 + (size_t)(r0 - 1) * D + ch, z1a, z1b);
+                    ld8(S2 + (size_t)(r0 - 2) * D + ch, z2a, z2b);
+                    for (int i = 1; i < w; ++i) { f32x4 qa, qb; ld8(S3 + (size_t)(r0 - i) * D + ch, qa, qb); sa += qa; sb2 += qb; }
+                }
 #pragma unroll 4
-                        for (int k = 0; k < 16; ++k) {
-                            const size_t ro = (size_t)(r0 + k) * D + ch;
-                            f32x4 b0, b1, z0a, z0b, p0a, p0b, oa, ob;
-                            ld8(S1 + ro, b0, b1);
-                            ld8(S2 + ro, z0a, z0b);
-                            ld8(S3 + ro, p0a, p0b);
-                            ld8(S3 + ro - (size_t)(w - 1) * D, oa, ob);
-                            sa += p0a; sb2 += p0b;
-                            st8(S1 + ro, b0 * (w0a * z2a + w1a * z1a + w2a * z0a), b1 * (w0b * z2b + w1b * z1b + w2b * z0b));
-                            st8(S0 + ro, sa * ic - p0a, sb2 * ic - p0b);
-                            sa -= oa; sb2 -= ob;
-                            z2a = z1a; z2b = z1b; z1a = z0a; z1b = z0b;
-                            const int t = r0 + k;
-                            if (t >= MP - 2) { float* o = o_csp + (size_t)(t - (MP - 2)) * D + ch; *(f32x4*)o = z0a; *(f32x4*)(o + 4) = z0b; }
-                            if (t >= MP - 15) { float* o = o_psp + (size_t)(t - (MP - 15)) * D + ch; *(f32x4*)o = p0a; *(f32x4*)(o + 4) = p0b; }
-                        }
-                    }
-                }
-            }
-            if (l + 1 < NL) {
-                LAS float* scr = (LAS float*)(lds + wid * 16384);
-                int off = 0;
-                transpose_matrix(p.in[4] + (size_t)(l + 1) * D * DIN, D, DIN, WIN, 1, scr, gw, NGW, lane, off);
+                for (int k = 0; k < 16; ++k) {
+                    const size_t ro = (size_t)(r0 + k) * D + ch;
+                    const int t = r0 + k;
+                    f32x4 b0, b1, z0a, z0b, p0a, p0b, oa = zero4, ob = zero4;
+                    ld8(S1 + ro, b0, b1);
+                    ld8(S2 + ro, z0a, z0b);
+                    ld8(S3 + ro, p0a, p0b);
+                    if (!head || t - (w - 1) >= 0) ld8(S3 + ro - (size_t)(w - 1) * D, oa, ob);
+                    const float ict = head ? 1.0f / (float)(t + 1 < w ? t + 1 : w) : ic;
+                    sa += p0a; sb2 += p0b;
+                    st8(S1 + ro, b0 * (w0a * z2a + w1a * z1a + w2a * z0a), b1 * (w0b * z2b + w1b * z1b + w2b * z0b));
+                    st8(S0 + ro, sa * ict - p0a, sb2 * ict - p0b);
+                    sa -= oa; sb2 -= ob;
+                    z2a = z1a; z2b = z1b; z1a = z0a; z1b = z0b;
+                    if (t >= MP - 2) { float* o = o_csp + (size_t)(t - (MP - 2)) * D + ch; *(f32x4*)o = z0a; *(f32x4*)(o + 4) = z0b; }
+                    if (t >= MP - 15) { float* o = o_psp + (size_t)(t - (MP - 15)) * D + ch; *(f32x4*)o = p0a; *(f32x4*)(o + 4) = p0b; }
+                }
+            }
+            if (wid == 0) {
+                const int it = bc, gi = it & 3, ch = gi * 256 + (lane & 31) * 8, w = 2 << gi;
+                const f32x4 w0a = *(const f32x4*)(cw + ch), w0b = *(const f32x4*)(cw + ch + 4);
+                const f32x4 w1a = *(const f32x4*)(cw + D + ch), w1b = *(const f32x4*)(cw + D + ch + 4);
+                const f32x4 w2a = *(const f32x4*)(cw + 2 * D + ch), w2b = *(const f32x4*)(cw + 2 * D + ch + 4);
+                const int rs = (it >> 2) * 2 + (lane >> 5), sb = rs >> 4, t = rs & 15;
+                const int cc = D + (ch >> 7) * 256 + (ch & 127);
+                const float* pr = PROJS + (size_t)rs * DIN;
+                const f32x4 b0 = *(const f32x4*)(pr + ch), b1 = *(const f32x4*)(pr + ch + 4);
+                const f32x4 z0a = *(const f32x4*)(pr + cc) * *(const f32x4*)(pr + cc + 128), z0b = *(const f32x4*)(pr + cc + 4) * *(const f32x4*)(pr + cc + 132);
+                const f32x4 p0a = *(const f32x4*)(pr + 3 * D + ch), p0b = *(const f32x4*)(pr + 3 * D + ch + 4);
+                f32x4 z1a, z1b, z2a, z2b;
+                if (t >= 1) { const float* q = pr - DIN; z1a = *(const f32x4*)(q + cc) * *(const f32x4*)(q + cc + 128); z1b = *(const f32x4*)(q + cc + 4) * *(const f32x4*)(q + cc + 132); }
+                else { const float* q = cconv + ((size_t)sb * 2 + 1) * D + ch; z1a = *(const f32x4*)q; z1b = *(const f32x4*)(q + 4); }
+                if (t >= 2) { const float* q = pr - 2 * DIN; z2a = *(const f32x4*)(q + cc) * *(const f32x4*)(q + cc + 128); z2b = *(const f32x4*)(q + cc + 4) * *(const f32x4*)(q + cc + 132); }
+                else { const float* q = cconv + ((size_t)sb * 2 + t) * D + ch; z2a = *(const f32x4*)q; z2b = *(const f32x4*)(q + 4); }
+                f32x4 sa = p0a, sb2 = p0b;
+                for (int i = 1; i < w; ++i) {
+                    const float* q = (t - i >= 0) ? pr - (size_t)i * DIN + 3 * D + ch : cpool + ((size_t)sb * 15 + (15 + t - i)) * D + ch;
+                    sa += *(const f32x4*)q; sb2 += *(const f32x4*)(q + 4);
+                }
+                const float ic = 1.0f / (float)w;
+                st8(YAS + (size_t)rs * D + ch, b0 * (w0a * z2a + w1a * z1a + w2a * z0a), b1 * (w0b * z2b + w1b * z1b + w2b * z0b));
+                st8(DDS + (size_t)rs * D + ch, sa * ic - p0a, sb2 * ic - p0b);
+                if (t >= SEQ_S - 2) { float* o = o_css + ((size_t)sb * 2 + (t - (SEQ_S - 2))) * D + ch; *(f32x4*)o = z0a; *(f32x4*)(o + 4) = z0b; }
+                if (t >= 1) { float* o = o_pss + ((size_t)sb * 15 + (t - 1)) * D + ch; *(f32x4*)o = p0a; *(f32x4*)(o + 4) = p0b; }
             }
         } else {
             const int half = ph == 6 ? 0 : 1;
-            const bf16_t* Y = half == 0 ? S1 : S5;
+            const bf16_t* Y = S5;
             const float* gpost = (half == 0 ? p.in[13] : p.in[17]) + (size_t)l * D;
             const float* gnext = half == 0 ? p.in[16] + (size_t)l * D : p.in[12] + (size_t)(l + 1 < NL ? l + 1 : l) * D;
             const bool from_input = (l == 0 && half == 0);
             f32x4 gp[4], gn[4];
 #pragma unroll
             for (int j = 0; j < 4; ++j) { gp[j] = *(const f32x4*)(gpost + lane * 4 + 256 * j); gn[j] = *(const f32x4*)(gnext + lane * 4 + 256 * j); }
-            for (int r = gw; r < MTOT; r += NGW) {
+            const int nrow = 8 + ((wid == 0 && bc < MS) ? 1 : 0);
+            for (int i = 0; i < nrow; ++i) {
+                const int r = i < 8 ? pm_t * 256 + mem_t * 64 + wid * 8 + i : MP + bc;
                 const float* xr = from_input ? (r < MP ? p.in[0] + (size_t)r * D : p.in[1] + (size_t)(r - MP) * D) : X + (size_t)r * D;
                 bf16_t* hr = r < MP ? S0 + (size_t)r * D : HS + (size_t)(r - MP) * D;
                 f32x4 xv[4], yv[4]; float s = 0.f;
@@ -673,14 +679,19 @@
                 float s2 = 0.f;
 #pragma unroll
                 for (int j = 0; j < 4; ++j) { xv[j] = xv[j] + yv[j] * rs * gp[j]; s2 += (xv[j][0] * xv[j][0] + xv[j][1] * xv[j][1]) + (xv[j][2] * xv[j][2] + xv[j][3] * xv[j][3]);
-                    *(f32x4*)(X + (size_t)r * D + lane * 4 + 256 * j) = xv[j]; }
+                    st16_wt(X + (size_t)r * D + lane * 4 + 256 * j, __builtin_bit_cast(u32x4, xv[j])); }
                 const float rs2 = rsqrtf(wave_sum(s2) * (1.f / D) + EPS);
 #pragma unroll
                 for (int j = 0; j < 4; ++j) { u32x2 o; o.x = cvt_pk_bf16(xv[j][0] * rs2 * gn[j][0], xv[j][1] * rs2 * gn[j][1]); o.y = cvt_pk_bf16(xv[j][2] * rs2 * gn[j][2], xv[j][3] * rs2 * gn[j][3]);
-                    *(u32x2*)(hr + lane * 4 + 256 * j) = o; }
-            }
-        }
-        if (step + 1 < p.nsteps) GRID_BAR();
+                    st8_wt(hr + lane * 4 + 256 * j, o); }
+            }
+            if (half == 1 && l + 1 < NL) {
+                LAS float* scr = (LAS float*)(lds + wid * 16384);
+                int off = 0;
+                transpose_matrix(p.in[4] + (size_t)(l + 1) * D * DIN, D, DIN, WIN, 1, scr, gw, NGW, lane, off);
+            }
+        }
+        if (step + 1 < p.nsteps) step_sync(ws + WS_BAR, pm_t, step);
     }
 }
 
@@ -696,7 +707,7 @@
         grid = cus * per_cu;
     }
     if (grid < 0) return;
-    (void)hipMemsetAsync((unsigned char*)d_ws + WS_BAR, 0, 16384, stream);
+    (void)hipMemsetAsync((unsigned char*)d_ws + WS_BAR, 0, CTL_BYTES, stream);
     Params p{};
     for (int i = 0; i < 18; ++i) p.in[i] = (const float*)d_in[i];
     p.out = (float*)d_out; p.ws = (unsigned char*)d_ws; p.nsteps = NL * 10; p.pad = PROBE;
```

Measured after the change: 1.615 ms. Within noise of the previous version (-1.3%).
